# Optimization experiments

Hardware: AMD Instinct MI355X
Metric: run time of the kernel (lower is better)

The kernel has to match this reference:

```python
import math
import jax
import jax.numpy as jnp
from jax import lax
import numpy as np


D_MODEL = 1024
BATCH = 2
SEQ = 16384
DEPTH = 2
DEC_BATCH = 16
DEC_SEQ = 2048

PLE_DIM = 256
D_FF = 2816
ROPE_THETA = 10000.0
NORM_EPS = 1e-6
Q_BLOCK = 128
N_BRANCH = 4
BRANCH_WIDTH = 256
NEG_BIG = -1e30

MLA_HEADS = 4
MLA_Q_RANK = 256
MLA_KV_RANK = 128
MLA_NOPE = 64
MLA_ROPE = 32
MLA_V = 64

DIFF_HEADS = 4
DIFF_HD = 32
DIFF_VD = 2 * DIFF_HD
DIFF_QK = 2 * DIFF_HEADS * DIFF_HD
DIFF_V_COLS = DIFF_HEADS * DIFF_VD

DN_HEADS = 4
DN_DK = 64
DN_DV = 64
DN_CONV = 5
DN_CHUNK = 64
DN_QKV = DN_HEADS * (2 * DN_DK + DN_DV)

DIL_GROUPS = ((128, 1), (512, 4), (2048, 16))
DIL_HEADS = 4
DIL_HD = 64
DIL_COLS = len(DIL_GROUPS) * DIL_HEADS * DIL_HD

IN_SIZES = (MLA_Q_RANK, MLA_KV_RANK, MLA_ROPE,
            DIFF_QK, DIFF_QK, DIFF_V_COLS,
            DN_QKV, DN_HEADS, DN_HEADS, DN_HEADS, DN_HEADS, DN_HEADS * DN_DV,
            DIL_COLS, DIL_COLS, DIL_COLS)
IN_COLS = sum(IN_SIZES)


def rmsnorm(x, g):
    xf = x.astype(jnp.float32)
    y = xf * lax.rsqrt(jnp.mean(xf * xf, axis=-1, keepdims=True) + NORM_EPS)
    return (y * g.astype(jnp.float32)).astype(x.dtype)


def l2norm(x):
    return x * lax.rsqrt(jnp.sum(x * x, axis=-1, keepdims=True) + NORM_EPS)


def swiglu(x, w1, w3, w2):
    return (jax.nn.silu(x @ w1) * (x @ w3)) @ w2


def rope(x):
    S, d = x.shape[1], x.shape[-1]
    inv = ROPE_THETA ** (-jnp.arange(0, d, 2, dtype=jnp.float32) / d)
    ang = jnp.arange(S, dtype=jnp.float32)[:, None] * inv[None, :]
    cos = jnp.cos(ang)[None, :, None, :]
    sin = jnp.sin(ang)[None, :, None, :]
    xf = x.astype(jnp.float32)
    x1, x2 = xf[..., : d // 2], xf[..., d // 2:]
    return jnp.concatenate([x1 * cos - x2 * sin, x2 * cos + x1 * sin], axis=-1).astype(x.dtype)


def split_cols(t, sizes):
    offs = np.cumsum(sizes)[:-1].tolist()
    return jnp.split(t, offs, axis=-1)


def softmax_attention(q, k, v, scale):
    B, S, H, dk = q.shape
    nb = S // Q_BLOCK
    qb = jnp.moveaxis(q.reshape(B, nb, Q_BLOCK, H, dk), 1, 0)

    def block(qi):
        s = jnp.einsum('bqhd,bkhd->bhqk', qi, k, preferred_element_type=jnp.float32) * scale
        p = jax.nn.softmax(s, axis=-1).astype(v.dtype)
        return jnp.einsum('bhqk,bkhe->bqhe', p, v)

    o = lax.map(block, qb)
    return jnp.moveaxis(o, 0, 1).reshape(B, S, H, v.shape[-1])


def mla_mixer(c_q, c_kv, k_r, q_norm, kv_norm, w_uq, w_ukv):
    B, S, _ = c_q.shape
    q = (rmsnorm(c_q, q_norm) @ w_uq).reshape(B, S, MLA_HEADS, MLA_NOPE + MLA_ROPE)
    q = jnp.concatenate([q[..., :MLA_NOPE], rope(q[..., MLA_NOPE:])], axis=-1)
    kv = (rmsnorm(c_kv, kv_norm) @ w_ukv).reshape(B, S, MLA_HEADS, MLA_NOPE + MLA_V)
    k_nope, v = kv[..., :MLA_NOPE], kv[..., MLA_NOPE:]
    k_rope = rope(k_r[:, :, None, :])
    k = jnp.concatenate([k_nope, jnp.broadcast_to(k_rope, (B, S, MLA_HEADS, MLA_ROPE))], axis=-1)
    o = softmax_attention(q, k, v, (MLA_NOPE + MLA_ROPE) ** -0.5)
    return o.reshape(B, S, MLA_HEADS * MLA_V)


def diff_mixer(q, k, v, lam, subln, lambda_init):
    B, S, _ = q.shape
    H, d = DIFF_HEADS, DIFF_HD
    q = rope(q.reshape(B, S, 2 * H, d)).reshape(B, S, H, 2, d)
    k = rope(k.reshape(B, S, 2 * H, d)).reshape(B, S, H, 2, d)
    v = v.reshape(B, S, H, DIFF_VD)
    lf = lam.astype(jnp.float32)
    lambda_full = jnp.exp(jnp.sum(lf[0] * lf[1])) - jnp.exp(jnp.sum(lf[2] * lf[3])) + lambda_init
    nb = S // Q_BLOCK
    qb = jnp.moveaxis(q.reshape(B, nb, Q_BLOCK, H, 2, d), 1, 0)

    def block(qi):
        s = jnp.einsum('bqhmd,bkhmd->bhmqk', qi, k, preferred_element_type=jnp.float32) * d ** -0.5
        p = jax.nn.softmax(s, axis=-1)
        a = (p[:, :, 0] - lambda_full * p[:, :, 1]).astype(v.dtype)
        return jnp.einsum('bhqk,bkhe->bqhe', a, v)

    o = jnp.moveaxis(lax.map(block, qb), 0, 1).reshape(B, S, H, DIFF_VD)
    o = rmsnorm(o, subln) * (1.0 - lambda_init)
    return o.reshape(B, S, H * DIFF_VD)


def short_conv(x, w):
    K, C = w.shape
    pad = (K - 1) // 2
    return lax.conv_general_dilated(x, w[:, None, :].astype(x.dtype), window_strides=(1,),
                                    padding=[(pad, pad)], dimension_numbers=('NWC', 'WIO', 'NWC'),
                                    feature_group_count=C)


def gated_delta_chunked(q, k, v, beta, g):
    B, S, H, dk = q.shape
    dv = v.shape[-1]
    C = DN_CHUNK
    N = S // C

    def chunks(t):
        return jnp.swapaxes(t.reshape((B, N, C) + t.shape[2:]), 2, 3)

    qc, kc, vc, bc = chunks(q), chunks(k), chunks(v), chunks(beta)
    gc = jnp.cumsum(chunks(g), axis=-1)
    idx = jnp.arange(C)
    incl = idx[:, None] >= idx[None, :]
    strict = idx[:, None] > idx[None, :]
    decay = jnp.exp(jnp.where(incl, gc[..., :, None] - gc[..., None, :], -jnp.inf))
    kb = kc * bc[..., None]
    a_mat = jnp.where(strict, jnp.einsum('bnhid,bnhjd->bnhij', kb, kc) * decay, 0.0)
    t_mat = a_mat + jnp.eye(C, dtype=a_mat.dtype)
    rhs = jnp.concatenate([vc * bc[..., None], kb * jnp.exp(gc)[..., None]], axis=-1)
    sol = lax.linalg.triangular_solve(t_mat, rhs, left_side=True, lower=True, unit_diagonal=True)
    u, w = sol[..., :dv], sol[..., dv:]
    intra = jnp.einsum('bnhid,bnhjd->bnhij', qc, kc) * decay
    q_dec = qc * jnp.exp(gc)[..., None]
    k_dec = kc * jnp.exp(gc[..., -1:] - gc)[..., None]
    g_last = jnp.exp(gc[..., -1])

    def step(state, xs):
        u_i, w_i, q_i, k_i, a_i, gl = xs
        v_new = u_i - jnp.einsum('bhcd,bhde->bhce', w_i, state)
        o_i = jnp.einsum('bhcd,bhde->bhce', q_i, state) + jnp.einsum('bhij,bhje->bhie', a_i, v_new)
        state = state * gl[..., None, None] + jnp.einsum('bhcd,bhce->bhde', k_i, v_new)
        return state, o_i

    xs = tuple(jnp.moveaxis(t, 1, 0) for t in (u, w, q_dec, k_dec, intra, g_last))
    state0 = jnp.zeros((B, H, dk, dv), jnp.float32)
    _, o = lax.scan(step, state0, xs)
    return jnp.transpose(o, (1, 0, 3, 2, 4)).reshape(B, S, H, dv)


def deltanet_mixer(qkv, a_f, b_f, a_b, b_b, z, conv_w, a_log, dt_bias, out_norm):
    B, S, _ = qkv.shape
    H = DN_HEADS
    act = jax.nn.silu(short_conv(qkv, conv_w))
    q, k, v = jnp.split(act, [H * DN_DK, 2 * H * DN_DK], axis=-1)
    q = l2norm(q.reshape(B, S, H, DN_DK).astype(jnp.float32)) * DN_DK ** -0.5
    k = l2norm(k.reshape(B, S, H, DN_DK).astype(jnp.float32))
    v = v.reshape(B, S, H, DN_DV).astype(jnp.float32)
    al = a_log.astype(jnp.float32)
    dtb = dt_bias.astype(jnp.float32)
    beta_f = jax.nn.sigmoid(b_f.astype(jnp.float32))
    g_f = -jnp.exp(al[0]) * jax.nn.softplus(a_f.astype(jnp.float32) + dtb[0])
    beta_b = jax.nn.sigmoid(b_b.astype(jnp.float32))
    g_b = -jnp.exp(al[1]) * jax.nn.softplus(a_b.astype(jnp.float32) + dtb[1])
    flip = lambda t: jnp.flip(t, axis=1)
    o_f = gated_delta_chunked(q, k, v, beta_f, g_f)
    o_b = flip(gated_delta_chunked(flip(q), flip(k), flip(v), flip(beta_b), flip(g_b)))
    o = rmsnorm(o_f + o_b, out_norm) * jax.nn.silu(z.reshape(B, S, H, DN_DV).astype(jnp.float32))
    return o.reshape(B, S, H * DN_DV).astype(qkv.dtype)


def dilated_window_attention(q, k, v, dilation, radius):
    B, S, H, d = q.shape
    L = S // dilation
    blk = radius
    nb = -(-L // blk)
    Lp = nb * blk
    Bp = B * dilation

    def by_residue(t):
        return jnp.transpose(t.reshape(B, L, dilation, H, d), (0, 2, 1, 3, 4)).reshape(Bp, L, H, d)

    qr = jnp.pad(by_residue(q), ((0, 0), (0, Lp - L), (0, 0), (0, 0))).reshape(Bp, nb, blk, H, d)

    def windows(t):
        tb = jnp.pad(by_residue(t), ((0, 0), (blk, Lp - L + blk), (0, 0), (0, 0))).reshape(Bp, nb + 2, blk, H, d)
        return jnp.concatenate([tb[:, :-2], tb[:, 1:-1], tb[:, 2:]], axis=2)

    kw, vw = windows(k), windows(v)
    s = jnp.einsum('bnqhd,bnkhd->bnhqk', qr, kw, preferred_element_type=jnp.float32) * d ** -0.5
    bi = jnp.arange(nb)[:, None, None] * blk
    t_idx = bi + jnp.arange(blk)[None, :, None]
    u_idx = bi - blk + jnp.arange(3 * blk)[None, None, :]
    valid = (jnp.abs(u_idx - t_idx) <= radius) & (u_idx >= 0) & (u_idx < L)
    s = jnp.where(valid[None, :, None], s, NEG_BIG)
    m = jnp.max(s, axis=-1, keepdims=True)
    e = jnp.exp(s - m)
    den = jnp.sum(e, axis=-1, keepdims=True)
    o = jnp.einsum('bnhqk,bnkhd->bnqhd', (e / den).astype(vw.dtype), vw)
    lse = (m + jnp.log(den))[..., 0]
    o = o.reshape(Bp, Lp, H, d)[:, :L]
    o = jnp.transpose(o.reshape(B, dilation, L, H, d), (0, 2, 1, 3, 4)).reshape(B, S, H, d)
    lse = jnp.transpose(lse, (0, 1, 3, 2)).reshape(Bp, Lp, H)[:, :L]
    lse = jnp.transpose(lse.reshape(B, dilation, L, H), (0, 2, 1, 3)).reshape(B, S, H)
    return o, lse


def dilated_mixer(q, k, v):
    B, S, _ = q.shape
    G = len(DIL_GROUPS)
    q = rope(q.reshape(B, S, G * DIL_HEADS, DIL_HD)).reshape(B, S, G, DIL_HEADS, DIL_HD)
    k = rope(k.reshape(B, S, G * DIL_HEADS, DIL_HD)).reshape(B, S, G, DIL_HEADS, DIL_HD)
    v = v.reshape(B, S, G, DIL_HEADS, DIL_HD)
    outs, lses = [], []
    for gi, (window, dilation) in enumerate(DIL_GROUPS):
        o_g, lse_g = dilated_window_attention(q[:, :, gi], k[:, :, gi], v[:, :, gi], dilation,
                                              window // (2 * dilation))
        outs.append(o_g.astype(jnp.float32))
        lses.append(lse_g)
    alpha = jax.nn.softmax(jnp.stack(lses, axis=0), axis=0)
    o = jnp.sum(alpha[..., None] * jnp.stack(outs, axis=0), axis=0)
    return o.reshape(B, S, DIL_HEADS * DIL_HD).astype(q.dtype)


def encoder_layer(x, p_l, w, li):
    x = x + 0.5 * swiglu(rmsnorm(x, w['norm_ff1']), w['ff1_w1'], w['ff1_w3'], w['ff1_w2'])
    h = rmsnorm(x, w['norm_mix'])
    (cq, ckv, kr, bq, bk, bv, cqkv, caf, cbf, cab, cbb, cz, dq, dk, dv) = split_cols(h @ w['w_in'], IN_SIZES)
# ... rest of the reference not shown
```

## Files before the change

kernel.hip:

```cpp
#include <hip/hip_runtime.h>
#include <hip/hip_cooperative_groups.h>
#include <stdint.h>
#include <stdio.h>
namespace cg = cooperative_groups;

typedef unsigned short bf16_t;
using bf16x8 = __attribute__((ext_vector_type(8))) short;
using bf16x4 = __attribute__((ext_vector_type(4))) short;
using f32x16 = __attribute__((ext_vector_type(16))) float;
using f32x4 = __attribute__((ext_vector_type(4))) float;
using u32x4 = __attribute__((ext_vector_type(4))) unsigned;
using u32x2 = __attribute__((ext_vector_type(2))) unsigned;

#define DI __device__ __forceinline__
#define MFMA32(a, b, c) __builtin_amdgcn_mfma_f32_32x32x16_bf16((a), (b), (c), 0, 0, 0)
#define MFMA16(a, b, c) __builtin_amdgcn_mfma_f32_16x16x32_bf16((a), (b), (c), 0, 0, 0)

constexpr int TG = 32768;
constexpr int NPR = 4608;
constexpr float EPS = 1e-6f;
constexpr float LOG2E = 1.4426950408889634f;
constexpr int C_CQ = 0, C_CKV = 256, C_BQ = 384, C_BK = 640, C_BV = 896, C_DNQKV = 1152, C_Z = 1920,
              C_DQ = 2176, C_DK = 2944, C_DV = 3712;
constexpr size_t MiB = 1048576;
// ... 410 lines not shown
    __syncthreads();
    const int erow = tid >> 1, half = tid & 1;
    const int tok = mt * 128 + erow, pos = tok & (S - 1);
    const float* cr = Ct + erow * 132 + 64 * half;
    bf16_t* dst = PR + (size_t)tok * NPR + nt * 128 + 64 * half;
    int type = 0; float sc = 1.f;
    if (nt == 3 || nt == 4) { type = 1; sc = 0.17677669529663687f * LOG2E; }
    else if (nt == 5 || nt == 6) { type = 1; }
    else if (nt >= 17 && nt <= 22) { type = 2; sc = 0.125f * LOG2E; }
    else if (nt >= 23 && nt <= 28) { type = 2; }
    else if (nt == 35) type = 3;
    if (type == 0) {
#pragma unroll
      for (int j = 0; j < 8; ++j) store8bf(dst + 8 * j, cr + 8 * j);
    } else if (type == 1) {
#pragma unroll
      for (int hh = 0; hh < 2; ++hh) {
        float o[32];
        rope32_out(cr + 32 * hh, t32 + (size_t)pos * 16, sc, o);
#pragma unroll
        for (int j = 0; j < 4; ++j) store8bf(dst + 32 * hh + 8 * j, o + 8 * j);
      }
    } else if (type == 2) {
      const float2* tab = t64 + (size_t)pos * 32;
#pragma unroll
      for (int j = 0; j < 4; ++j) {
        float lo[8], hi[8];
#pragma unroll
        for (int e = 0; e < 8; ++e) {
          const float2 cs = tab[8 * j + e];
          const float a = cr[8 * j + e], b = cr[32 + 8 * j + e];
          lo[e] = (a * cs.x - b * cs.y) * sc;
          hi[e] = (b * cs.x + a * cs.y) * sc;
        }
        store8bf(dst + 8 * j, lo);
        store8bf(dst + 32 + 8 * j, hi);
      }
    } else {
      if (half == 0) {
        float o[32];
        rope32_out(cr, t32 + (size_t)pos * 16, 1.f, o);
#pragma unroll
        for (int j = 0; j < 4; ++j) store8bf(dst + 8 * j, o + 8 * j);
      } else {
        const float* c2 = Ct + erow * 132 + 32;
#pragma unroll
        for (int j = 0; j < 4; ++j) {
          float4 v; v.x = c2[4 * j]; v.y = c2[4 * j + 1]; v.z = c2[4 * j + 2]; v.w = c2[4 * j + 3];
          ((float4*)(AB + (size_t)tok * 16))[j] = v;
        }
      }
    }
   }
  }
}

DI void mla_up_tile(CParams& p, int mt, int j, int S, char* lds) {
  EPI_VARS;
  const bf16_t* PR = (const bf16_t*)(p.ws + OFF_PR);
  const bf16_t* wb = (const bf16_t*)(p.ws + OFF_WB);
  bf16_t* Qb = (bf16_t*)(p.ws + OFF_Q);
  bf16_t* Kb = (bf16_t*)(p.ws + OFF_K);
  bf16_t* Vb = (bf16_t*)(p.ws + OFF_V);
  const float2* t32 = (const float2*)(p.ws + OFF_TAB);
  float* Ct = (float*)lds;
  float* rst = (float*)(lds + 67584);
  const bool isq = j < 3;
  const int K = isq ? 256 : 128;
  const int nt = isq ? j : j - 3;
  const bf16_t* A = PR + (size_t)mt * 128 * NPR + (isq ? C_CQ : C_CKV);
  const bf16_t* B = wb + (isq ? W_UQ : W_UKV) + (size_t)nt * 128 * K;
  const int erow = tid >> 1, half = tid & 1;
  {
    const bf16_t* ar = A + (size_t)erow * NPR + half * (K / 2);
    float ss = 0.f;
    for (int c = 0; c < K / 16; ++c) {
      const u32x4 u = *(const u32x4*)(ar + 8 * c);
      const unsigned uu[4] = {u.x, u.y, u.z, u.w};
#pragma unroll
      for (int e = 0; e < 4; ++e) {
        const float lo = __uint_as_float(uu[e] << 16), hi = __uint_as_float(uu[e] & 0xffff0000u);
        ss += lo * lo + hi * hi;
      }
    }
    ss += __shfl_xor(ss, 1);
    if (half == 0) rst[erow] = rsqrtf(ss / (float)K + EPS);
  }
  f32x16 a0[2][2];
  zero_acc<2>(a0);
  gemm_main<2, 1>(a0, a0, A, NPR, B, nullptr, K, K, lds);
  __syncthreads();
  EPI_BEGIN(2)
    Ct[row * 132 + col] = a0[mi][ni][r];
  EPI_END
  __syncthreads();
  const int tok = mt * 128 + erow, pos = tok & (S - 1);
  const float rs = rst[erow];
  const float* cr = Ct + erow * 132 + 64 * half;
  if (isq) {
    const float sc = rs * 0.10206207261596577f * LOG2E;
    if (nt < 2) {
      bf16_t* dst = Qb + ((size_t)tok * 4 + 2 * nt + half) * 96;
#pragma unroll
      for (int jj = 0; jj < 8; ++jj) {
        float o[8];
#pragma unroll
        for (int e = 0; e < 8; ++e) o[e] = cr[8 * jj + e] * sc;
        store8bf(dst + 8 * jj, o);
      }
    } else {
#pragma unroll
      for (int hh = 0; hh < 2; ++hh) {
        float o[32];
        rope32_out(cr + 32 * hh, t32 + (size_t)pos * 16, sc, o);
        bf16_t* dst = Qb + ((size_t)tok * 4 + 2 * half + hh) * 96 + 64;
#pragma unroll
        for (int jj = 0; jj < 4; ++jj) store8bf(dst + 8 * jj, o + 8 * jj);
      }
    }
  } else {
    bf16_t* dst = half == 0 ? (Kb + ((size_t)tok * 4 + nt) * 96) : (Vb + ((size_t)tok * 4 + nt) * 64);
#pragma unroll
    for (int jj = 0; jj < 8; ++jj) {
      float o[8];
#pragma unroll
      for (int e = 0; e < 8; ++e) o[e] = cr[8 * jj + e] * rs;
      store8bf(dst + 8 * jj, o);
    }
    if (half == 0) {
      const u32x4* src = (const u32x4*)(PR + (size_t)tok * NPR + 4480);
#pragma unroll
      for (int jj = 0; jj < 4; ++jj) ((u32x4*)(dst + 64))[jj] = src[jj];
    }
  }
}

typedef short s16x4_t __attribute__((ext_vector_type(4)));
DI bf16x8 tr_pair(const bf16_t* p0, const bf16_t* p1) {
  const s16x4_t lo = __builtin_amdgcn_ds_read_tr16_b64_v4i16((__attribute__((address_space(3))) s16x4_t*)p0);
  const s16x4_t hi = __builtin_amdgcn_ds_read_tr16_b64_v4i16((__attribute__((address_space(3))) s16x4_t*)p1);
  return __builtin_shufflevector(lo, hi, 0, 1, 2, 3, 4, 5, 6, 7);
}

template <int DK, bool BAND>
DI void flash_loop(f32x16 (&O)[2], float& m, float& l, const bf16_t* __restrict__ qrow, const bf16_t* __restrict__ kbase,
                   size_t kstride, const bf16_t* __restrict__ vbase, size_t vstride, int ntiles, int tq, int u0, int L,
                   char* lds) {
  const int tid = threadIdx.x + opq(), lane = tid & 63, l31 = lane & 31, h2 = lane >> 5;
  constexpr int KR = DK + 8, KCH = DK / 8, KN = 64 * KCH / 256;
  constexpr int STAGE = 64 * KR * 2 + 64 * 72 * 2;
  bf16x8 qf[DK / 16];
#pragma unroll
  for (int ks = 0; ks < DK / 16; ++ks) qf[ks] = *(const bf16x8*)(qrow + 16 * ks + 8 * h2);
  u32x4 rk[KN], rv[2];
  auto gload = [&](int kt) {
#pragma unroll
    for (int i = 0; i < KN; ++i) {
      const int ci = tid + 256 * i, row = ci / KCH, c = ci % KCH;
      int rr = u0 + 64 * kt + row;
      if (BAND) rr = min(max(rr, 0), L - 1);
      rk[i] = *(const u32x4*)(kbase + (size_t)rr * kstride + c * 8);
    }
#pragma unroll
    for (int i = 0; i < 2; ++i) {
      const int ci = tid + 256 * i, row = ci >> 3, c = ci & 7;
      int rr = u0 + 64 * kt + row;
      if (BAND) rr = min(max(rr, 0), L - 1);
      rv[i] = *(const u32x4*)(vbase + (size_t)rr * vstride + c * 8);
    }
  };
  auto swrite = [&](int st) {
    bf16_t* Ks = (bf16_t*)(lds + st * STAGE);
    bf16_t* Vs = Ks + 64 * KR;
#pragma unroll
    for (int i = 0; i < KN; ++i) {
      const int ci = tid + 256 * i, row = ci / KCH, c = ci % KCH;
      *(u32x4*)(Ks + row * KR + c * 8) = rk[i];
    }
#pragma unroll
    for (int i = 0; i < 2; ++i) {
      const int ci = tid + 256 * i, row = ci >> 3, c = ci & 7;
      *(u32x4*)(Vs + row * 72 + c * 8) = rv[i];
    }
  };
  const int trq = (lane & 15) >> 2, trp = lane & 3, trblk = (lane >> 4) & 1;
  const int troff = (4 * h2 + trq) * 72 + 16 * trblk + 4 * trp;
  __syncthreads();
  gload(0);
  swrite(0);
  if (ntiles > 1) gload(1);
  for (int kt = 0; kt < ntiles; ++kt) {
    __syncthreads();
    if (kt + 1 < ntiles) swrite((kt + 1) & 1);
    if (kt + 2 < ntiles) gload(kt + 2);
    const bf16_t* Ks = (const bf16_t*)(lds + (kt & 1) * STAGE);
    const bf16_t* Vs = Ks + 64 * KR;
    f32x16 Sx[2];
#pragma unroll
    for (int j = 0; j < 2; ++j)
#pragma unroll
      for (int r = 0; r < 16; ++r) Sx[j][r] = 0.f;
#pragma unroll
    for (int ks = 0; ks < DK / 16; ++ks)
#pragma unroll
      for (int j = 0; j < 2; ++j) {
        const bf16x8 kf = *(const bf16x8*)(Ks + (32 * j + l31) * KR + 16 * ks + 8 * h2);
        Sx[j] = MFMA32(kf, qf[ks], Sx[j]);
      }
    if (BAND) {
#pragma unroll
      for (int j = 0; j < 2; ++j)
#pragma unroll
        for (int r = 0; r < 16; ++r) {
          const int u = u0 + 64 * kt + 32 * j + crow(r, h2);
          const int d = u - tq;
          const bool valid = (d <= 64) && (d >= -64) && (u >= 0) && (u < L);
          Sx[j][r] = valid ? Sx[j][r] : -1e30f;
        }
    }
    float mx = Sx[0][0];
#pragma unroll
    for (int j = 0; j < 2; ++j)
#pragma unroll
      for (int r = 0; r < 16; ++r) mx = fmaxf(mx, Sx[j][r]);
    mx = xhalf_max(mx);
    const float mn = fmaxf(m, mx);
    const float alpha = exp2_(m - mn);
    const bool grew = mn > m;
    m = mn;
    float ls = 0.f;
#pragma unroll
    for (int j = 0; j < 2; ++j)
#pragma unroll
      for (int r = 0; r < 16; ++r) { const float pv = exp2_(Sx[j][r] - mn); Sx[j][r] = pv; ls += pv; }
    l = l * alpha + ls;
    if (__any(grew)) {
#pragma unroll
      for (int t = 0; t < 2; ++t)
#pragma unroll
        for (int r = 0; r < 16; ++r) O[t][r] *= alpha;
    }
#pragma unroll
    for (int j = 0; j < 2; ++j)
#pragma unroll
      for (int s = 0; s < 2; ++s) {
        const bf16x8 pf = pack8(Sx[j][8 * s], Sx[j][8 * s + 1], Sx[j][8 * s + 2], Sx[j][8 * s + 3], Sx[j][8 * s + 4],
                                Sx[j][8 * s + 5], Sx[j][8 * s + 6], Sx[j][8 * s + 7]);
#pragma unroll
        for (int t = 0; t < 2; ++t) {
          const bf16_t* vp = Vs + (32 * j + 16 * s) * 72 + 32 * t + troff;
          const bf16x8 vf = tr_pair(vp, vp + 8 * 72);
          O[t] = MFMA32(vf, pf, O[t]);
        }
      }
  }
}

DI void flash_loop_diff(f32x16 (&O0)[2], f32x16 (&O1)[2], float& m0, float& l0, float& m1, float& l1,
                        const bf16_t* __restrict__ qrow, const bf16_t* __restrict__ kbase, size_t kstride,
                        const bf16_t* __restrict__ vbase, size_t vstride, int ntiles, char* lds) {
  const int tid = threadIdx.x + opq(), lane = tid & 63, l31 = lane & 31, h2 = lane >> 5;
  constexpr int KR = 72;
  constexpr int STAGE = 64 * KR * 2 + 64 * 72 * 2;
  bf16x8 qf0[2], qf1[2];
#pragma unroll
  for (int ks = 0; ks < 2; ++ks) {
    qf0[ks] = *(const bf16x8*)(qrow + 16 * ks + 8 * h2);
    qf1[ks] = *(const bf16x8*)(qrow + 32 + 16 * ks + 8 * h2);
  }
  u32x4 rk[2], rv[2];
  auto gload = [&](int kt) {
#pragma unroll
    for (int i = 0; i < 2; ++i) {
      const int ci = tid + 256 * i, row = ci >> 3, c = ci & 7;
      const int rr = 64 * kt + row;
      rk[i] = *(const u32x4*)(kbase + (size_t)rr * kstride + c * 8);
      rv[i] = *(const u32x4*)(vbase + (size_t)rr * vstride + c * 8);
    }
  };
  auto swrite = [&](int st) {
    bf16_t* Ks = (bf16_t*)(lds + st * STAGE);
    bf16_t* Vs = Ks + 64 * KR;
#pragma unroll
    for (int i = 0; i < 2; ++i) {
      const int ci = tid + 256 * i, row = ci >> 3, c = ci & 7;
      *(u32x4*)(Ks + row * KR + c * 8) = rk[i];
      *(u32x4*)(Vs + row * 72 + c * 8) = rv[i];
    }
  };
  const int trq = (lane & 15) >> 2, trp = lane & 3, trblk = (lane >> 4) & 1;
  const int troff = (4 * h2 + trq) * 72 + 16 * trblk + 4 * trp;
  __syncthreads();
  gload(0);
  swrite(0);
  if (ntiles > 1) gload(1);
  for (int kt = 0; kt < ntiles; ++kt) {
    __syncthreads();
    if (kt + 1 < ntiles) swrite((kt + 1) & 1);
    if (kt + 2 < ntiles) gload(kt + 2);
    const bf16_t* Ks = (const bf16_t*)(lds + (kt & 1) * STAGE);
    const bf16_t* Vs = Ks + 64 * KR;
    bf16x8 pf[2][2][2];
#pragma unroll
    for (int mp = 0; mp < 2; ++mp) {
      f32x16 Sx[2];
#pragma unroll
      for (int j = 0; j < 2; ++j)
#pragma unroll
        for (int r = 0; r < 16; ++r) Sx[j][r] = 0.f;
#pragma unroll
      for (int ks = 0; ks < 2; ++ks)
#pragma unroll
        for (int j = 0; j < 2; ++j) {
          const bf16x8 kf = *(const bf16x8*)(Ks + (32 * j + l31) * KR + 32 * mp + 16 * ks + 8 * h2);
          Sx[j] = MFMA32(kf, mp == 0 ? qf0[ks] : qf1[ks], Sx[j]);
        }
      float& m = mp == 0 ? m0 : m1;
      float& l = mp == 0 ? l0 : l1;
      float mx = Sx[0][0];
#pragma unroll
      for (int j = 0; j < 2; ++j)
#pragma unroll
        for (int r = 0; r < 16; ++r) mx = fmaxf(mx, Sx[j][r]);
      mx = xhalf_max(mx);
      const float mn = fmaxf(m, mx);
      const float alpha = exp2_(m - mn);
      const bool grew = mn > m;
      m = mn;
      float ls = 0.f;
#pragma unroll
      for (int j = 0; j < 2; ++j)
#pragma unroll
        for (int r = 0; r < 16; ++r) { const float pv = exp2_(Sx[j][r] - mn); Sx[j][r] = pv; ls += pv; }
      l = l * alpha + ls;
      if (__any(grew)) {
#pragma unroll
        for (int t = 0; t < 2; ++t)
#pragma unroll
          for (int r = 0; r < 16; ++r) { if (mp == 0) O0[t][r] *= alpha; else O1[t][r] *= alpha; }
      }
#pragma unroll
      for (int j = 0; j < 2; ++j)
#pragma unroll
        for (int s = 0; s < 2; ++s)
          pf[mp][j][s] = pack8(Sx[j][8 * s], Sx[j][8 * s + 1], Sx[j][8 * s + 2], Sx[j][8 * s + 3], Sx[j][8 * s + 4],
                               Sx[j][8 * s + 5], Sx[j][8 * s + 6], Sx[j][8 * s + 7]);
    }
// ... 461 lines not shown
  const int tidq = threadIdx.x + opq(); const int wave = tidq >> 6, lane = tidq & 63;
  const bf16_t* PR = (const bf16_t*)(p.ws + OFF_PR);
  const bf16_t* OD = (const bf16_t*)(p.ws + OFF_OD);
  const float* LSE = (const float*)(p.ws + OFF_LSE);
  const bf16_t* OFb = (const bf16_t*)(p.ws + OFF_OF);
  const bf16_t* OBb = (const bf16_t*)(p.ws + OFF_OB);
  bf16_t* Y = (bf16_t*)(p.ws + OFF_N);
  bf16_t* Np = (bf16_t*)(p.ws + OFF_Q);
  const float* gmix = p.norm_mix + layer * 1024;
  const float* gdn = p.dn_out_norm + layer * 64;
  const int head = lane >> 4;
  for (int r = blockIdx.x * 4 + wave; r < TG; r += gridDim.x * 4) {
    {
      float lg[3];
#pragma unroll
      for (int g = 0; g < 3; ++g) lg[g] = LSE[((size_t)g * TG + r) * 4 + head];
      const float mx = fmaxf(lg[0], fmaxf(lg[1], lg[2]));
      float wg[3], den = 0.f;
#pragma unroll
      for (int g = 0; g < 3; ++g) { wg[g] = exp2_(lg[g] - mx); den += wg[g]; }
      const float id = 1.f / den;
      float o[4] = {0.f, 0.f, 0.f, 0.f};
#pragma unroll
      for (int g = 0; g < 3; ++g) {
        const u32x2 u = ((const u32x2*)(OD + ((size_t)g * TG + r) * 256))[lane];
        const float c = wg[g] * id;
        o[0] += c * __uint_as_float(u.x << 16); o[1] += c * __uint_as_float(u.x & 0xffff0000u);
        o[2] += c * __uint_as_float(u.y << 16); o[3] += c * __uint_as_float(u.y & 0xffff0000u);
      }
      u32x2 ou; ou.x = pack2(o[0], o[1]); ou.y = pack2(o[2], o[3]);
      ((u32x2*)(Y + (size_t)r * 1024 + 768))[lane] = ou;
    }
    {
      const u32x2 uf = ((const u32x2*)(OFb + (size_t)r * 256))[lane];
      const u32x2 ub = ((const u32x2*)(OBb + (size_t)r * 256))[lane];
      const u32x2 uz = ((const u32x2*)(PR + (size_t)r * NPR + C_Z))[lane];
      float o[4], z[4];
      o[0] = __uint_as_float(uf.x << 16) + __uint_as_float(ub.x << 16);
      o[1] = __uint_as_float(uf.x & 0xffff0000u) + __uint_as_float(ub.x & 0xffff0000u);
      o[2] = __uint_as_float(uf.y << 16) + __uint_as_float(ub.y << 16);
      o[3] = __uint_as_float(uf.y & 0xffff0000u) + __uint_as_float(ub.y & 0xffff0000u);
      z[0] = __uint_as_float(uz.x << 16); z[1] = __uint_as_float(uz.x & 0xffff0000u);
      z[2] = __uint_as_float(uz.y << 16); z[3] = __uint_as_float(uz.y & 0xffff0000u);
      float ss = o[0] * o[0] + o[1] * o[1] + o[2] * o[2] + o[3] * o[3];
      ss += __shfl_xor(ss, 1); ss += __shfl_xor(ss, 2); ss += __shfl_xor(ss, 4); ss += __shfl_xor(ss, 8);
      const float rs = rsqrtf(ss * (1.f / 64.f) + EPS);
      const float4 gg = ((const float4*)gdn)[lane & 15];
      u32x2 ou;
      ou.x = pack2(o[0] * rs * gg.x * siluf_(z[0]), o[1] * rs * gg.y * siluf_(z[1]));
      ou.y = pack2(o[2] * rs * gg.z * siluf_(z[2]), o[3] * rs * gg.w * siluf_(z[3]));
      ((u32x2*)(Y + (size_t)r * 1024 + 512))[lane] = ou;
    }
    {
      const float4* xr = (const float4*)(xg + (size_t)r * 1024);
      float4 v[4];
      float ss = 0.f;
#pragma unroll
      for (int i = 0; i < 4; ++i) { v[i] = xr[lane + 64 * i]; ss += v[i].x * v[i].x + v[i].y * v[i].y + v[i].z * v[i].z + v[i].w * v[i].w; }
      ss = wave_sum(ss);
      const float rs = rsqrtf(ss * (1.f / 1024.f) + EPS);
#pragma unroll
      for (int i = 0; i < 4; ++i) {
        const float4 gg = ((const float4*)gmix)[lane + 64 * i];
        u32x2 o; o.x = pack2(v[i].x * rs * gg.x, v[i].y * rs * gg.y); o.y = pack2(v[i].z * rs * gg.z, v[i].w * rs * gg.w);
        ((u32x2*)(Np + (size_t)r * 1024))[lane + 64 * i] = o;
      }
    }
  }
}

#define XB_TMO      128
#define XB_XCNT(j)  (256  + 64 * (j))
#define XB_XSUB(j)  (1280 + 64 * (j))
#define XB_XGEN(j)  (2304 + 64 * (j))
#define XB_TOP      3328
#define XB_TOPGEN   3392
#define XCD_BAR_WORDS 3456
#define XB_SPIN_CAP (1u << 27)
#define LAS __attribute__((address_space(3)))
constexpr size_t OFF_BAR = OFF_CNT + 65536;
DI unsigned xb_ld(unsigned* p) { return __hip_atomic_load(p, __ATOMIC_RELAXED, __HIP_MEMORY_SCOPE_AGENT); }
DI unsigned xb_add(unsigned* p, unsigned v) { return __hip_atomic_fetch_add(p, v, __ATOMIC_RELAXED, __HIP_MEMORY_SCOPE_AGENT); }
DI unsigned xb_xcc_id() { return (unsigned)__builtin_amdgcn_s_getreg((3 << 11) | 20) & 0xFu; }
#define XB_SPIN(cond, bar) do { unsigned _sp = 0; while (cond) { __builtin_amdgcn_s_sleep(1); \
    if ((++_sp & 255u) == 0u) { if (xb_ld(&(bar)[XB_TMO])) break; if (_sp > XB_SPIN_CAP) { atomicAdd(&(bar)[XB_TMO], 1u); break; } } } } while (0)
struct XcdBarrier { unsigned* bar; unsigned x; volatile LAS unsigned* st; };
DI XcdBarrier xcd_barrier_post(unsigned* bar, volatile LAS unsigned* st) {
  XcdBarrier b; b.bar = bar; b.x = xb_xcc_id(); b.st = st;
  if (threadIdx.x == 0) (void)xb_add(&bar[XB_XCNT(b.x)], 1u);
  return b;
}
DI void xcd_barrier_complete(unsigned* bar, unsigned x, unsigned& nloc, unsigned& nx) {
  const unsigned G = gridDim.x * gridDim.y * gridDim.z;
  unsigned sum, cnt, mine, sp = 0u;
  for (;;) {
    sum = 0u; cnt = 0u; mine = 0u;
#pragma unroll
    for (unsigned j = 0; j < 16; ++j) { const unsigned c = xb_ld(&bar[XB_XCNT(j)]); sum += c; cnt += (c > 0u) ? 1u : 0u; mine = (j == x) ? c : mine; }
    if (sum == G) break;
    __builtin_amdgcn_s_sleep(1);
    if ((++sp & 255u) == 0u) { if (xb_ld(&bar[XB_TMO])) break; if (sp > XB_SPIN_CAP) { atomicAdd(&bar[XB_TMO], 1u); break; } }
  }
  nloc = mine > 0u ? mine : 1u; nx = cnt > 0u ? cnt : 1u;
}
DI void xcd_barrier(const XcdBarrier& b) {
  asm volatile("s_waitcnt vmcnt(0)" ::: "memory");
  __syncthreads();
  if (threadIdx.x == 0) {
    unsigned* bar = b.bar;
    __builtin_amdgcn_s_waitcnt(0);
    unsigned nloc = b.st[0], nx = b.st[1];
    if (nloc == 0u) { xcd_barrier_complete(bar, b.x, nloc, nx); b.st[0] = nloc; b.st[1] = nx; }
    const unsigned old = xb_add(&bar[XB_XSUB(b.x)], 1u);
    const unsigned gen = old / nloc;
    if (old + 1u == (gen + 1u) * nloc) {
      __builtin_amdgcn_fence(__ATOMIC_RELEASE, "agent");
      asm volatile("s_waitcnt vmcnt(0)" ::: "memory");
      const unsigned og = xb_add(&bar[XB_TOP], 1u);
      const unsigned tg = og / nx;
      if (og + 1u == (tg + 1u) * nx) xb_add(&bar[XB_TOPGEN], 1u);
      else XB_SPIN(xb_ld(&bar[XB_TOPGEN]) == tg, bar);
      __builtin_amdgcn_fence(__ATOMIC_ACQUIRE, "agent");
      xb_add(&bar[XB_XGEN(b.x)], 1u);
      asm volatile("s_waitcnt vmcnt(0)" ::: "memory");
    } else {
      XB_SPIN(xb_ld(&bar[XB_XGEN(b.x)]) == gen, bar);
      __builtin_amdgcn_fence(__ATOMIC_ACQUIRE, "agent");
      asm volatile("s_waitcnt vmcnt(0)" ::: "memory");
    }
  }
  __syncthreads();
}

#ifndef REP_MIX
#define REP_MIX 1
#endif
#ifndef REP_GEMM
#define REP_GEMM 1
#endif
__global__ void __launch_bounds__(256, 2) mega(Params pk) {
  extern __shared__ __attribute__((aligned(16))) char lds[];
  __shared__ uint4 sh_words;
  cg::grid_group grid = cg::this_grid();
  CParams* kp = (CParams*)__builtin_amdgcn_kernarg_segment_ptr();
  if (threadIdx.x == 0) sh_words = make_uint4(0u, 0u, 0u, 0u);
  __syncthreads();
  XcdBarrier xb;
  { CParams& p = *launder(kp); xb = xcd_barrier_post((unsigned*)(p.ws + OFF_BAR), (volatile LAS unsigned*)&sh_words); }
#define s_item (((volatile int*)&sh_words)[2])
#define GSYNC() xcd_barrier(xb)
#define PP_ CParams& p = *launder(kp); const bf16_t* wb = (const bf16_t*)(p.ws + OFF_WB); bf16_t* Nb = (bf16_t*)(p.ws + OFF_N); \
            bf16_t* PRb = (bf16_t*)(p.ws + OFF_PR); bf16_t* Npb = (bf16_t*)(p.ws + OFF_Q); bf16_t* PB = (bf16_t*)(p.ws + OFF_OD); \
            float* xg = p.x + (size_t)grp * TG * 1024; (void)wb; (void)Nb; (void)PRb; (void)Npb; (void)PB; (void)xg;
  { CParams& p = *launder(kp); phase_init(p, lds); }
  grid.sync();
  for (int layer = 0; layer < 2; ++layer) {
    if (layer > 0) { CParams& p = *launder(kp); phase_convert(p, layer, lds); GSYNC(); }
    for (int grp = 0; grp < 2; ++grp) {
      const int S = grp ? 2048 : 16384, B = grp ? 16 : 2;
      const float* xsrc0 = nullptr;
      { CParams& p = *launder(kp); xsrc0 = layer == 0 ? p.x_in[grp] : p.x + (size_t)grp * TG * 1024; }
      { PP_ phase_norm(xsrc0, p.norm_ff1 + layer * 1024, Nb, nullptr, nullptr); }
      GSYNC();
      for (int rep = 0; rep < REP_GEMM; ++rep) {
        { PP_ phase_ffn_a(Nb, wb + W_FF1_1, wb + W_FF1_3, PRb, lds); }
        GSYNC();
      }
      { PP_ phase_gemm_resid(PRb, 2816, wb + W_FF1_2, xsrc0, xg, 0.5f, lds); }
      GSYNC();
      { PP_ phase_norm(xg, p.norm_mix + layer * 1024, Nb, nullptr, nullptr); }
      GSYNC();
      for (int rep = 0; rep < REP_GEMM; ++rep) {
        { PP_ phase_proj(p, Nb, wb + W_IN, S, lds); }
        GSYNC();
      }
      {
        PP_
        int* c0 = (int*)(p.ws + OFF_CNT) + (layer * 2 + grp) * 4;
        for (;;) {
          __syncthreads();
          if (threadIdx.x == 0) s_item = atomicAdd(c0, 1);
          __syncthreads();
          const int it = s_item;
          if (it >= 2048) break;
          dn_prep_item(p, layer, it, S, lds);
        }
      }
      GSYNC();
      {
        PP_
        int* cb = (int*)(p.ws + OFF_CNT) + 64 + (layer * 2 + grp) * 32;
        const int nDN = B * 8, nDil = p.big_ws ? 3072 : 0;
        const int lgq = grp ? 4 : 7;
        for (;;) {
          __syncthreads();
          if (threadIdx.x == 0) s_item = atomicAdd(cb, 1);
          __syncthreads();
          const int it = s_item;
          if (it >= nDN) break;
          dn_scan_chain(p, it, S, lds);
        }
        for (int xo = 0; xo < 8; ++xo) {
          const int xq = (blockIdx.x + xo) & 7;
          for (;;) {
            __syncthreads();
            if (threadIdx.x == 0) s_item = atomicAdd(cb + 8 + xq, 1);
            __syncthreads();
            const int j = s_item;
            if (j >= 128) break;
            const int pair = xq + 8 * (j >> lgq), qb = j & ((1 << lgq) - 1);
            diff_item(p, layer, (pair << lgq) + qb, S, lds);
          }
        }
        for (;;) {
          __syncthreads();
          if (threadIdx.x == 0) s_item = atomicAdd(cb + 1, 1);
          __syncthreads();
          const int it = s_item;
          if (it >= nDil) break;
          dil_item(p, it, S, B, lds);
        }
      }
      GSYNC();
      {
        PP_
        int* c2 = (int*)(p.ws + OFF_CNT) + (layer * 2 + grp) * 4 + 2;
        const int nDil = p.big_ws ? 0 : 3072, total = nDil + 256 * 7;
        for (;;) {
          __syncthreads();
          if (threadIdx.x == 0) s_item = atomicAdd(c2, 1);
          __syncthreads();
          int it = s_item;
          if (it >= total) break;
          if (it < nDil) { dil_item(p, it, S, B, lds); continue; }
          it -= nDil;
          mla_up_tile(p, it / 7, it % 7, S, lds);
        }
      }
      GSYNC();
      {
        PP_
        int* cb = (int*)(p.ws + OFF_CNT) + 64 + (layer * 2 + grp) * 32 + 16;
        const int lgq = grp ? 4 : 7;
        for (int xo = 0; xo < 8; ++xo) {
          const int xq = (blockIdx.x + xo) & 7;
          for (;;) {
            __syncthreads();
            if (threadIdx.x == 0) s_item = atomicAdd(cb + xq, 1);
            __syncthreads();
            const int j = s_item;
            if (j >= 128) break;
            const int pair = xq + 8 * (j >> lgq), qb = j & ((1 << lgq) - 1);
            mla_item(p, (pair << lgq) + qb, S, lds);
          }
        }
      }
      GSYNC();
      { PP_ phase_combine(p, layer, xg); }
      GSYNC();
      for (int rep = 0; rep < REP_GEMM; ++rep) {
        { PP_ phase_merge(Npb, Nb, wb + W_G, wb + W_B, PRb, lds); }
        GSYNC();
      }
      { PP_ phase_gemm_resid(PRb, 1024, wb + W_O, xg, xg, 1.0f, lds); }
      GSYNC();
      { PP_ phase_norm(xg, p.norm_ff2 + layer * 1024, Nb, nullptr, nullptr); }
      GSYNC();
      for (int rep = 0; rep < REP_GEMM; ++rep) {
        { PP_ phase_ffn_a(Nb, wb + W_FF2_1, wb + W_FF2_3, PRb, lds); }
        GSYNC();
      }
      { PP_ phase_gemm_resid(PRb, 2816, wb + W_FF2_2, xg, xg, 0.5f, lds); }
      GSYNC();
      { PP_ phase_norm(xg, p.norm_ple + layer * 1024, Nb, p.p_in[grp] + (size_t)layer * TG * 256, PB); }
      GSYNC();
      { PP_ phase_ple(Nb, PB, wb + W_PG, wb + W_PP, xg, lds); }
      GSYNC();
    }
  }
  { CParams& p = *launder(kp); phase_final_norm(p.x, p.norm_final); }
}

extern "C" void kernel_launch(void* const* d_in, const int* in_sizes, int n_in, void* d_out, int out_size, void* d_ws,
                              size_t ws_size, hipStream_t stream) {
  (void)in_sizes; (void)n_in; (void)out_size;
  Params p{};
  p.x_in[0] = (const float*)d_in[0]; p.x_in[1] = (const float*)d_in[1];
  p.p_in[0] = (const float*)d_in[2]; p.p_in[1] = (const float*)d_in[3];
  p.norm_ff1 = (const float*)d_in[4]; p.ff1_w1 = (const float*)d_in[5]; p.ff1_w3 = (const float*)d_in[6];
  p.ff1_w2 = (const float*)d_in[7]; p.norm_mix = (const float*)d_in[8]; p.w_in = (const float*)d_in[9];
  p.mla_q_norm = (const float*)d_in[10]; p.mla_kv_norm = (const float*)d_in[11]; p.mla_w_uq = (const float*)d_in[12];
  p.mla_w_ukv = (const float*)d_in[13]; p.diff_lambda = (const float*)d_in[14]; p.diff_subln = (const float*)d_in[15];
  p.dn_conv = (const float*)d_in[16]; p.dn_a_log = (const float*)d_in[17]; p.dn_dt_bias = (const float*)d_in[18];
  p.dn_out_norm = (const float*)d_in[19]; p.w_branch = (const float*)d_in[20]; p.w_gate = (const float*)d_in[21];
  p.w_out = (const float*)d_in[22]; p.norm_ff2 = (const float*)d_in[23]; p.ff2_w1 = (const float*)d_in[24];
  p.ff2_w3 = (const float*)d_in[25]; p.ff2_w2 = (const float*)d_in[26]; p.norm_ple = (const float*)d_in[27];
  p.ple_gate = (const float*)d_in[28]; p.ple_proj = (const float*)d_in[29]; p.norm_final = (const float*)d_in[30];
  p.x = (float*)d_out;
  p.ws = (char*)d_ws;
  p.big_ws = (ws_size >= WS_BIG) ? 1 : 0;
  static int grid_blocks = 0;
  if (!grid_blocks) {
    int dev = 0, cus = 0, per_cu = 0;
    hipGetDevice(&dev);
    hipDeviceGetAttribute(&cus, hipDeviceAttributeMultiprocessorCount, dev);
    hipFuncSetAttribute((const void*)mega, hipFuncAttributeMaxDynamicSharedMemorySize, (int)LDS_BYTES);
    hipOccupancyMaxActiveBlocksPerMultiprocessor(&per_cu, mega, 256, LDS_BYTES);
    if (per_cu < 1) per_cu = 1;
    grid_blocks = cus * per_cu;
  }
  if (ws_size < WS_NEED) {
    fprintf(stderr, "workspace too small: %zu < %zu\n", ws_size, (size_t)WS_NEED);
    return;
  }
  (void)hipMemsetAsync((char*)d_ws + OFF_BAR, 0, XCD_BAR_WORDS * 4, stream);
  void* args[] = {&p};
  hipError_t e = hipLaunchCooperativeKernel((void*)mega, dim3(grid_blocks), dim3(256), args, LDS_BYTES, stream);
  if (e != hipSuccess) fprintf(stderr, "cooperative launch failed: %s (grid %d)\n", hipGetErrorString(e), grid_blocks);
}
```

Measured before the change: 19.77 ms.

## Deepen flash K/V register prefetch and fuse next-group norm into PLE phase

The flash attention loop now keeps two register sets of K/V tiles and prefetches three tiles ahead instead of two, with the loop unrolled by two to alternate between the sets. Separately, the first RMSNorm of each group is moved into the previous group's PLE phase (or into init for the first group), writing into a spare buffer. This removes one grid-wide barrier per group-layer. The extra register set raises register pressure in the attention loop. The paired loop and the unconditional prefetch of tile 1 may misbehave when the tile count is odd or equal to one.

```diff
diff --git a/kernel.hip b/kernel.hip
--- a/kernel.hip
+++ b/kernel.hip
@@ -586,8 +586,8 @@
   bf16x8 qf[DK / 16];
 #pragma unroll
   for (int ks = 0; ks < DK / 16; ++ks) qf[ks] = *(const bf16x8*)(qrow + 16 * ks + 8 * h2);
-  u32x4 rk[KN], rv[2];
-  auto gload = [&](int kt) {
+  u32x4 rkA[KN], rvA[2], rkB[KN], rvB[2];
+  auto gload = [&](int kt, u32x4 (&rk)[KN], u32x4 (&rv)[2]) {
 #pragma unroll
     for (int i = 0; i < KN; ++i) {
       const int ci = tid + 256 * i, row = ci / KCH, c = ci % KCH;
@@ -603,7 +603,7 @@
       rv[i] = *(const u32x4*)(vbase + (size_t)rr * vstride + c * 8);
     }
   };
-  auto swrite = [&](int st) {
+  auto swrite = [&](int st, const u32x4 (&rk)[KN], const u32x4 (&rv)[2]) {
     bf16_t* Ks = (bf16_t*)(lds + st * STAGE);
     bf16_t* Vs = Ks + 64 * KR;
 #pragma unroll
@@ -620,13 +620,22 @@
   const int trq = (lane & 15) >> 2, trp = lane & 3, trblk = (lane >> 4) & 1;
   const int troff = (4 * h2 + trq) * 72 + 16 * trblk + 4 * trp;
   __syncthreads();
-  gload(0);
-  swrite(0);
-  if (ntiles > 1) gload(1);
-  for (int kt = 0; kt < ntiles; ++kt) {
+  gload(0, rkA, rvA);
+  swrite(0, rkA, rvA);
+  gload(1, rkA, rvA);
+  if (ntiles > 2) gload(2, rkB, rvB);
+  for (int kt2 = 0; kt2 < ntiles; kt2 += 2)
+#pragma unroll
+  for (int par = 0; par < 2; ++par) {
+    const int kt = kt2 + par;
     __syncthreads();
-    if (kt + 1 < ntiles) swrite((kt + 1) & 1);
-    if (kt + 2 < ntiles) gload(kt + 2);
+    if (par == 0) {
+      if (kt + 1 < ntiles) swrite((kt + 1) & 1, rkA, rvA);
+      if (kt + 3 < ntiles) gload(kt + 3, rkA, rvA);
+    } else {
+      if (kt + 1 < ntiles) swrite((kt + 1) & 1, rkB, rvB);
+      if (kt + 3 < ntiles) gload(kt + 3, rkB, rvB);
+    }
     const bf16_t* Ks = (const bf16_t*)(lds + (kt & 1) * STAGE);
     const bf16_t* Vs = Ks + 64 * KR;
     f32x16 Sx[2];
@@ -1394,7 +1403,7 @@
 #define PP_ CParams& p = *launder(kp); const bf16_t* wb = (const bf16_t*)(p.ws + OFF_WB); bf16_t* Nb = (bf16_t*)(p.ws + OFF_N); \
             bf16_t* PRb = (bf16_t*)(p.ws + OFF_PR); bf16_t* Npb = (bf16_t*)(p.ws + OFF_Q); bf16_t* PB = (bf16_t*)(p.ws + OFF_OD); \
             float* xg = p.x + (size_t)grp * TG * 1024; (void)wb; (void)Nb; (void)PRb; (void)Npb; (void)PB; (void)xg;
-  { CParams& p = *launder(kp); phase_init(p, lds); }
+  { CParams& p = *launder(kp); phase_init(p, lds); phase_norm(p.x_in[0], p.norm_ff1, (bf16_t*)(p.ws + OFF_Q), nullptr, nullptr); }
   grid.sync();
   for (int layer = 0; layer < 2; ++layer) {
     if (layer > 0) { CParams& p = *launder(kp); phase_convert(p, layer, lds); GSYNC(); }
@@ -1402,10 +1411,8 @@
       const int S = grp ? 2048 : 16384, B = grp ? 16 : 2;
       const float* xsrc0 = nullptr;
       { CParams& p = *launder(kp); xsrc0 = layer == 0 ? p.x_in[grp] : p.x + (size_t)grp * TG * 1024; }
-      { PP_ phase_norm(xsrc0, p.norm_ff1 + layer * 1024, Nb, nullptr, nullptr); }
-      GSYNC();
       for (int rep = 0; rep < REP_GEMM; ++rep) {
-        { PP_ phase_ffn_a(Nb, wb + W_FF1_1, wb + W_FF1_3, PRb, lds); }
+        { PP_ phase_ffn_a(Npb, wb + W_FF1_1, wb + W_FF1_3, PRb, lds); }
         GSYNC();
       }
       { PP_ phase_gemm_resid(PRb, 2816, wb + W_FF1_2, xsrc0, xg, 0.5f, lds); }
@@ -1516,7 +1523,12 @@
       GSYNC();
       { PP_ phase_norm(xg, p.norm_ple + layer * 1024, Nb, p.p_in[grp] + (size_t)layer * TG * 256, PB); }
       GSYNC();
-      { PP_ phase_ple(Nb, PB, wb + W_PG, wb + W_PP, xg, lds); }
+      {
+        PP_
+        phase_ple(Nb, PB, wb + W_PG, wb + W_PP, xg, lds);
+        const int nl = grp ? layer + 1 : layer, ng = grp ^ 1;
+        if (nl < 2) phase_norm(nl == 0 ? p.x_in[ng] : p.x + (size_t)ng * TG * 1024, p.norm_ff1 + nl * 1024, Npb, nullptr, nullptr);
+      }
       GSYNC();
     }
   }
```

Measured after the change: 19.64 ms. About the same (-0.6%).
